# Optimization experiments

Measured on AMD Instinct MI355X. Metric: run time of the kernel, lower is better.

Reference implementation:

```python
"""Hybrid diffusion / flow-matching backbone: 2 interleaved layers over latent tokens with a context prefix.

Layer i uses token mixer (i mod 2): 0 = differential attention (Diff-Transformer) with 2-D axial rotary
positions on the latent grid; 1 = FNet-style Fourier mixing over 8 channel groups. Every layer is followed
by a dense SwiGLU FFN. Every sub-layer uses sandwich RMSNorm (pre and post) with adaLN shift/scale/gate from
SiLU(c) (latent tokens) or SiLU(c_ctx) (context tokens) through the layer's linear map.
Context tokens share the trunk weights, read only context tokens, carry no position; latent queries attend
in one softmax to all latent keys plus all context keys.

Inputs:  x (BATCH, SEQ, D_MODEL), c (BATCH, D_MODEL), ctx (BATCH, CTX_LEN, D_MODEL), c_ctx (D_MODEL,), weights.
Output:  latent stream (BATCH, SEQ, D_MODEL).
"""
import math
import jax, jax.numpy as jnp
from jax import lax

D_MODEL = 2048
BATCH = 4
SEQ = 4096
DEPTH = 2

GRID_W = 64
CTX_LEN = 256
N_MIXERS = 2
N_ATTN_LAYERS = (DEPTH + N_MIXERS - 1) // N_MIXERS
N_FOURIER_LAYERS = DEPTH // N_MIXERS
HEAD_DIM = 64
VALUE_DIM = 2 * HEAD_DIM
N_HEADS = D_MODEL // VALUE_DIM
Q_WIDTH = N_HEADS * 2 * HEAD_DIM
ATTN_WIDTH = N_HEADS * VALUE_DIM
ATTN_SCALE = HEAD_DIM ** -0.5
Q_BLOCK = 128
ROPE_THETA = 10000.0
ROPE_FREQS = HEAD_DIM // 4
FOURIER_GROUPS = 8
FOURIER_WIDTH = D_MODEL
FOURIER_GROUP_DIM = FOURIER_WIDTH // FOURIER_GROUPS
FFN_HIDDEN = ((8 * D_MODEL // 3 + 255) // 256) * 256
RMS_EPS = 1e-6


def rms_norm(x, g):
    xf = x.astype(jnp.float32)
    y = xf * lax.rsqrt(jnp.mean(xf * xf, axis=-1, keepdims=True) + RMS_EPS)
    return (y * g.astype(jnp.float32)).astype(x.dtype)


def ada_params(cond, w_mod, b_mod):
    m = jax.nn.silu(cond) @ w_mod + b_mod
    return jnp.split(m[..., None, :], 6, axis=-1)


def modulate(h, shift, scale):
    return h * (1.0 + scale) + shift


def axial_rope_tables(n_tokens):
    rows_count = n_tokens // GRID_W
    row = jnp.repeat(jnp.arange(rows_count), GRID_W)
    col = jnp.tile(jnp.arange(GRID_W), rows_count)
    inv_freq = ROPE_THETA ** (-jnp.arange(ROPE_FREQS, dtype=jnp.float32) / ROPE_FREQS)
    ang = jnp.stack([row[:, None] * inv_freq, col[:, None] * inv_freq], axis=1)
    return jnp.cos(ang), jnp.sin(ang)


def apply_axial_rope(x, cos, sin):
    xs = x.reshape(x.shape[:-1] + (2, 2, ROPE_FREQS))
    xa, xb = xs[..., 0, :], xs[..., 1, :]
    c = cos[None, :, None, None].astype(x.dtype)
    s = sin[None, :, None, None].astype(x.dtype)
    out = jnp.stack([xa * c - xb * s, xb * c + xa * s], axis=-2)
    return out.reshape(x.shape)


def diff_attention(h_lat, h_ctx, w_qkv, w_o, lam, subln_g, lambda_init, cos, sin, with_ctx_queries):
    B, N, _ = h_lat.shape
    Lc = h_ctx.shape[1]
    lf = lam.astype(jnp.float32)
    lam_full = jnp.exp(jnp.sum(lf[0] * lf[1])) - jnp.exp(jnp.sum(lf[2] * lf[3])) + lambda_init

    q_l, k_l, v_l = jnp.split(h_lat @ w_qkv, [Q_WIDTH, 2 * Q_WIDTH], axis=-1)
    q_l = apply_axial_rope(q_l.reshape(B, N, N_HEADS, 2, HEAD_DIM), cos, sin)
    k_l = apply_axial_rope(k_l.reshape(B, N, N_HEADS, 2, HEAD_DIM), cos, sin)
    v_l = v_l.reshape(B, N, N_HEADS, VALUE_DIM)
    k_c, v_c = jnp.split(h_ctx @ w_qkv[:, Q_WIDTH:], 2, axis=-1)
    k_c = k_c.reshape(B, Lc, N_HEADS, 2, HEAD_DIM)
    v_c = v_c.reshape(B, Lc, N_HEADS, VALUE_DIM)
    k_all = jnp.concatenate([k_l, k_c], axis=1)
    v_all = jnp.concatenate([v_l, v_c], axis=1)

    def attend(q, k, v):
        s = jnp.einsum('bqhcd,bkhcd->bhcqk', q, k).astype(jnp.float32) * ATTN_SCALE
        p = jax.nn.softmax(s, axis=-1)
        a = (p[:, :, 0] - lam_full * p[:, :, 1]).astype(v.dtype)
        o = jnp.einsum('bhqk,bkhe->bqhe', a, v)
        o = rms_norm(o, subln_g) * (1.0 - lambda_init)
        return o.reshape(o.shape[0], o.shape[1], ATTN_WIDTH)

    n_blocks = N // Q_BLOCK
    q_blocks = q_l.reshape(B, n_blocks, Q_BLOCK, N_HEADS, 2, HEAD_DIM).swapaxes(0, 1)
    o_l = lax.map(lambda qb: attend(qb, k_all, v_all), q_blocks)
    y_l = o_l.swapaxes(0, 1).reshape(B, N, ATTN_WIDTH) @ w_o
    y_c = None
    if with_ctx_queries:
        q_c = (h_ctx @ w_qkv[:, :Q_WIDTH]).reshape(B, Lc, N_HEADS, 2, HEAD_DIM)
        y_c = attend(q_c, k_c, v_c) @ w_o
    return y_l, y_c


def fourier_mix(h, w_in, w_out):
    B, N, _ = h.shape
    u = (h @ w_in).reshape(B, N, FOURIER_GROUPS, FOURIER_GROUP_DIM).astype(jnp.float32)
    f = jnp.fft.fft2(u, axes=(1, 3), norm='ortho').real
    return f.astype(h.dtype).reshape(B, N, FOURIER_WIDTH) @ w_out


def swiglu(h, w_gu, w_down):
    g, u = jnp.split(h @ w_gu, 2, axis=-1)
    return (jax.nn.silu(g) * u) @ w_down


def setup_inputs(seed: int = 0) -> dict:
    key = jax.random.key(seed)
    ks = jax.random.split(key, 16)
    nrm = jax.random.normal
    D = D_MODEL
    return {
        'x': nrm(ks[0], (BATCH, SEQ, D), jnp.float32),
        'c': nrm(ks[1], (BATCH, D), jnp.float32),
        'ctx': nrm(ks[2], (BATCH, CTX_LEN, D), jnp.float32),
        'c_ctx': nrm(ks[3], (D,), jnp.float32),
        'mod_w': nrm(ks[4], (DEPTH, D, 6 * D), jnp.float32) * (0.5 * D ** -0.5),
        'mod_b': 0.01 * nrm(ks[5], (DEPTH, 6 * D), jnp.float32),
        'norm_g': 1.0 + 0.05 * nrm(ks[6], (DEPTH, 4, D), jnp.float32),
        'ffn_w_gu': nrm(ks[7], (DEPTH, D, 2 * FFN_HIDDEN), jnp.float32) * D ** -0.5,
        'ffn_w_down': nrm(ks[8], (DEPTH, FFN_HIDDEN, D), jnp.float32) * FFN_HIDDEN ** -0.5,
        'attn_w_qkv': nrm(ks[9], (N_ATTN_LAYERS, D, 2 * Q_WIDTH + ATTN_WIDTH), jnp.float32) * D ** -0.5,
        'attn_w_o': nrm(ks[10], (N_ATTN_LAYERS, ATTN_WIDTH, D), jnp.float32) * ATTN_WIDTH ** -0.5,
        'attn_lambda': 0.1 * nrm(ks[11], (N_ATTN_LAYERS, 4, HEAD_DIM), jnp.float32),
        'attn_subln_g': 1.0 + 0.05 * nrm(ks[12], (N_ATTN_LAYERS, VALUE_DIM), jnp.float32),
        'four_w_in': nrm(ks[13], (N_FOURIER_LAYERS, D, FOURIER_WIDTH), jnp.float32) * D ** -0.5,
        'four_w_out': nrm(ks[14], (N_FOURIER_LAYERS, FOURIER_WIDTH, D), jnp.float32) * FOURIER_WIDTH ** -0.5,
    }


def reference(x, c, ctx, c_ctx, mod_w, mod_b, norm_g, ffn_w_gu, ffn_w_down, attn_w_qkv, attn_w_o,
              attn_lambda, attn_subln_g, four_w_in, four_w_out):
    n_tokens = x.shape[1]
    cos, sin = axial_rope_tables(n_tokens)
    x_c = ctx
    last_ctx_reader = max(i for i in range(DEPTH) if i % N_MIXERS == 0)
    for i in range(DEPTH):
        j = i // N_MIXERS
        is_attn = (i % N_MIXERS) == 0
        ctx_update = i < last_ctx_reader
        need_h_c = ctx_update or (is_attn and i <= last_ctx_reader)
        g = norm_g[i]
        sh1, sc1, gt1, sh2, sc2, gt2 = ada_params(c, mod_w[i], mod_b[i])
        h_l = modulate(rms_norm(x, g[0]), sh1, sc1)
        if need_h_c:
            csh1, csc1, cgt1, csh2, csc2, cgt2 = ada_params(c_ctx, mod_w[i], mod_b[i])
            h_c = modulate(rms_norm(x_c, g[0]), csh1, csc1)
        if is_attn:
            lambda_init = 0.8 - 0.6 * math.exp(-0.3 * i)
            y_l, y_c = diff_attention(h_l, h_c, attn_w_qkv[j], attn_w_o[j], attn_lambda[j], attn_subln_g[j],
                                      lambda_init, cos, sin, ctx_update)
        else:
            y_l = fourier_mix(h_l, four_w_in[j], four_w_out[j])
            y_c = fourier_mix(h_c, four_w_in[j], four_w_out[j]) if ctx_update else None
        x = x + gt1 * rms_norm(y_l, g[1])
        x = x + gt2 * rms_norm(swiglu(modulate(rms_norm(x, g[2]), sh2, sc2), ffn_w_gu[i], ffn_w_down[i]), g[3])
        if ctx_update:
            x_c = x_c + cgt1 * rms_norm(y_c, g[1])
            x_c = x_c + cgt2 * rms_norm(swiglu(modulate(rms_norm(x_c, g[2]), csh2, csc2), ffn_w_gu[i], ffn_w_down[i]), g[3])
    return x
```

## Files before the change

### kernel.hip

```cpp
#include <hip/hip_runtime.h>
#include <hip/hip_cooperative_groups.h>
#include <cstdio>
#include <cstdint>
namespace cg = cooperative_groups;

#define LAS __attribute__((address_space(3)))
typedef unsigned short bf16_t;
typedef short bf16x8 __attribute__((ext_vector_type(8)));
typedef short s16x4 __attribute__((ext_vector_type(4)));
typedef float f32x4 __attribute__((ext_vector_type(4)));
typedef float f32x2 __attribute__((ext_vector_type(2)));
typedef float f32x16 __attribute__((ext_vector_type(16)));
typedef unsigned u32x4 __attribute__((ext_vector_type(4)));
typedef unsigned u32x2 __attribute__((ext_vector_type(2)));

constexpr int D = 2048, NB = 4, SEQ = 4096, M = NB * SEQ, LC = 256, MC = NB * LC, MT = M + MC;
constexpr int NH = 16, HD = 64, VD = 128, NQKV = 6144, FF = 5632, NGU = 2 * FF, SK = SEQ + LC;
constexpr float RMS_EPS = 1e-6f;
constexpr float QSCALE = 0.125f * 1.4426950408889634f;

constexpr size_t MiB = 1u << 20;
constexpr size_t WS_ADA = 1 * MiB;
constexpr size_t WS_ROPE = 1 * MiB + 768 * 1024;
constexpr size_t WS_D1 = 2 * MiB;
// ... 131 lines not shown
#undef PG8_SB
#undef PG8_STAGE
#undef PG8_LDA
#undef PG8_LDB
#undef PG8_MMA
#undef PG8_WAIT_V
#undef PG8_WAIT_L
#undef PG8_BAR
#undef PG8_SCHED
}

struct SchedStd {
    int nM, nN, G, c, lda, ldb, ldc;
    __device__ __forceinline__ bool next(int i, Unit& u) const {
        const int L = i * G + c; if (L >= nM * nN) return false;
        swz_order(L, nM, nN, u.pm, u.pn);
        u.aoff = (size_t)u.pm * BM * lda * 2; u.boff = (size_t)u.pn * BM * ldb * 2; u.coff = (size_t)u.pm * BM * ldc + (size_t)u.pn * BM; return true;
    }
};
struct SchedQKV {
    int G, c;
    __device__ __forceinline__ bool next(int i, Unit& u) const {
        const int L = i * G + c; if (L >= 1536 + 64) return false;
        if (L < 1536) swz_order(L, 64, 24, u.pm, u.pn); else { const int l2 = L - 1536; u.pm = 64 + (l2 & 3); u.pn = 8 + (l2 >> 2); }
        u.aoff = (size_t)u.pm * BM * D * 2; u.boff = (size_t)u.pn * BM * D * 2; u.coff = 0; return true;
    }
};
struct SchedInT {
    int G, c;
    __device__ __forceinline__ bool next(int i, Unit& u) const {
        const int L = i * G + c; if (L >= 512) return false;
        swz_order(L, 8, 64, u.pm, u.pn);
        u.aoff = (size_t)u.pm * BM * D * 2; u.boff = (size_t)u.pn * BM * D * 2;
        u.coff = ((size_t)((u.pn >> 4) * D + u.pm * BM)) * SEQ + (u.pn & 15) * BM; return true;
    }
};
struct SchedCols {
    int G, c, nU, ldb;
    __device__ __forceinline__ bool next(int i, Unit& u) const {
        const int L = i * G + c; if (L >= nU) return false;
        size_t z = 0; asm volatile("" : "+s"(z));
        u.pm = 0; u.pn = L; u.aoff = z; u.boff = (size_t)L * BM * ldb * 2; u.coff = 0; return true;
    }
};
struct SchedChan {
    int G, c;
    __device__ __forceinline__ bool next(int i, Unit& u) const {
        const int L = i * G + c; if (L >= 512) return false;
        u.pm = L >> 3; u.pn = L & 7;
        size_t z = 0; asm volatile("" : "+s"(z));
        u.aoff = ((size_t)u.pm * BM * 4096 + u.pn * 512) * 2; u.boff = z; u.coff = (size_t)u.pm * BM * D + u.pn * BM; return true;
    }
};

struct EpiPlain {
    bf16_t* O; int ldc;
    __device__ __forceinline__ void operator()(const f32x4 (&acc)[2][2][4][2], const Unit& u, int wr, int wc, int fr, int fq) const {
        bf16_t* base = O + u.coff + (size_t)(wr * 64 + fr) * ldc + wc * 32 + 8 * fq;
#pragma unroll
        for (int ai = 0; ai < 2; ++ai)
#pragma unroll
            for (int m = 0; m < 4; ++m) { bf16_t* rowp = base + (size_t)(ai * HALF + m * 16) * ldc;
#pragma unroll
                for (int bj = 0; bj < 2; ++bj) { const f32x4 v0 = acc[ai][bj][m][0], v1 = acc[ai][bj][m][1];
                    u32x4 w; w.x = cvt_pk_bf16(v0[0], v0[1]); w.y = cvt_pk_bf16(v0[2], v0[3]); w.z = cvt_pk_bf16(v1[0], v1[1]); w.w = cvt_pk_bf16(v1[2], v1[3]);
                    *(u32x4*)(rowp + bj * HALF) = w; } }
    }
};
struct EpiSwiGLU {
    bf16_t* O;
    __device__ __forceinline__ void operator()(const f32x4 (&acc)[2][2][4][2], const Unit& u, int wr, int wc, int fr, int fq) const {
        bf16_t* base = O + (size_t)(u.pm * BM + wr * 64 + fr) * FF + u.pn * 128 + wc * 32 + 8 * fq;
#pragma unroll
        for (int ai = 0; ai < 2; ++ai)
#pragma unroll
            for (int m = 0; m < 4; ++m) { bf16_t* rowp = base + (size_t)(ai * HALF + m * 16) * FF;
                float o[8];
#pragma unroll
                for (int n = 0; n < 2; ++n)
#pragma unroll
                    for (int j = 0; j < 4; ++j) { const float gv = acc[ai][0][m][n][j], uv = acc[ai][1][m][n][j];
                        o[n * 4 + j] = gv * uv * __builtin_amdgcn_rcpf(1.f + __builtin_amdgcn_exp2f(-1.4426950408889634f * gv)); }
                u32x4 w; w.x = cvt_pk_bf16(o[0], o[1]); w.y = cvt_pk_bf16(o[2], o[3]); w.z = cvt_pk_bf16(o[4], o[5]); w.w = cvt_pk_bf16(o[6], o[7]);
                *(u32x4*)rowp = w; }
    }
};
struct EpiFft1 {
    bf16_t* A2; const f32x2* tw;
    __device__ __forceinline__ void operator()(const f32x4 (&acc)[2][2][4][2], const Unit& u, int wr, int wc, int fr, int fq) const {
#pragma unroll
        for (int bj = 0; bj < 2; ++bj) { const int gcol = u.pn * 8 + 4 * bj + wc, b = gcol >> 11, col = gcol & 2047;
#pragma unroll
            for (int m = 0; m < 4; ++m) { const int k1 = 16 * m + fr; float re[8], im[8];
#pragma unroll
                for (int n = 0; n < 2; ++n)
#pragma unroll
                    for (int j = 0; j < 4; ++j) { const int r = 2 * (8 * fq + 4 * n + j) + wr; const f32x2 t = tw[k1 * r];
                        const float ar = acc[0][bj][m][n][j], ai = acc[1][bj][m][n][j];
                        re[n * 4 + j] = ar * t.x + ai * t.y; im[n * 4 + j] = ai * t.x - ar * t.y; }
                bf16_t* dst = A2 + (((size_t)(b * 32 + (k1 >> 1)) * D + col) * 256) + (k1 & 1) * 128 + wr * 32 + 8 * fq;
                u32x4 w; w.x = cvt_pk_bf16(re[0], re[1]); w.y = cvt_pk_bf16(re[2], re[3]); w.z = cvt_pk_bf16(re[4], re[5]); w.w = cvt_pk_bf16(re[6], re[7]);
                *(u32x4*)dst = w;
                w.x = cvt_pk_bf16(im[0], im[1]); w.y = cvt_pk_bf16(im[2], im[3]); w.z = cvt_pk_bf16(im[4], im[5]); w.w = cvt_pk_bf16(im[6], im[7]);
                *(u32x4*)(dst + 64) = w; } }
    }
};
struct EpiFft2 {
    bf16_t* X;
    __device__ __forceinline__ void operator()(const f32x4 (&acc)[2][2][4][2], const Unit& u, int wr, int wc, int fr, int fq) const {
        const int bk = u.pn >> 3, b = bk >> 5, k1p = bk & 31, gq = u.pn & 7;
#pragma unroll
        for (int ai = 0; ai < 2; ++ai)
#pragma unroll
            for (int m = 0; m < 4; ++m) { const int k2 = 16 * m + fr, tok = b * SEQ + 2 * k1p + ai + 64 * k2;
                bf16_t* rowp = X + (size_t)tok * 4096 + gq * 512 + wr * 256 + wc * 32 + 8 * fq;
#pragma unroll
                for (int bj = 0; bj < 2; ++bj) { const f32x4 v0 = acc[ai][bj][m][0], v1 = acc[ai][bj][m][1];
                    u32x4 w; w.x = cvt_pk_bf16(v0[0], v0[1]); w.y = cvt_pk_bf16(v0[2], v0[3]); w.z = cvt_pk_bf16(v1[0], v1[1]); w.w = cvt_pk_bf16(v1[2], v1[3]);
                    *(u32x4*)(rowp + bj * HALF) = w; } }
    }
};
struct EpiQKV {
    bf16_t *Q, *K, *V; const float* rope;
    __device__ __forceinline__ void operator()(const f32x4 (&acc)[2][2][4][2], const Unit& u, int wr, int wc, int fr, int fq) const {
        const int sec = u.pn >> 3, h0 = (u.pn & 7) * 2;
        const bool latent = u.pm < 64;
        const int b = latent ? (u.pm >> 4) : (u.pm - 64);
        const int tok0 = (latent ? (u.pm & 15) * 256 : SEQ) + wr * 64 + fr;
        const int cm = wc >> 1, axis = wc & 1;
#pragma unroll
        for (int ai = 0; ai < 2; ++ai)
#pragma unroll
            for (int m = 0; m < 4; ++m) {
                const int tok = tok0 + ai * HALF + m * 16;
                f32x4 c4 = {1.f, 1.f, 1.f, 1.f}, s4 = {0.f, 0.f, 0.f, 0.f};
                if (sec < 2 && latent) { const int pos = axis ? (tok & 63) : (tok >> 6); c4 = *(const f32x4*)(rope + pos * 16 + 4 * fq); s4 = *(const f32x4*)(rope + 1024 + pos * 16 + 4 * fq); }
#pragma unroll
                for (int bj = 0; bj < 2; ++bj) {
                    const int h = h0 + bj;
                    f32x4 v0 = acc[ai][bj][m][0], v1 = acc[ai][bj][m][1];
                    bf16_t* dst;
                    if (sec < 2) {
                        const f32x4 a = v0 * c4 - v1 * s4, bb = v1 * c4 + v0 * s4; v0 = a; v1 = bb;
                        if (sec == 0) { v0 = v0 * QSCALE; v1 = v1 * QSCALE; dst = Q + ((size_t)(((b * NH + h) * 2 + cm) * SEQ + tok)) * HD + axis * 32 + 8 * fq; }
                        else dst = K + ((size_t)(((b * NH + h) * 2 + cm) * SK + tok)) * HD + axis * 32 + 8 * fq;
                    } else dst = V + ((size_t)((b * NH + h) * SK + tok)) * VD + wc * 32 + 8 * fq;
                    u32x4 w; w.x = cvt_pk_bf16(v0[0], v0[1]); w.y = cvt_pk_bf16(v0[2], v0[3]); w.z = cvt_pk_bf16(v1[0], v1[1]); w.w = cvt_pk_bf16(v1[2], v1[3]);
                    *(u32x4*)dst = w;
                }
            }
    }
};
}

namespace att {
constexpr int NT = SK / 64;
constexpr int PD = 3, NS = PD + 1;
constexpr int KSL = 16384, VSL = 16384;
constexpr int KR = 0, VR = NS * KSL;
constexpr int XCH = 0, OST = 65536, SUBG = 132 * 1024, LAMO = SUBG + 512;
static_assert(VR + NS * VSL <= SUBG, "attention rings overlap the constants");
constexpr float THR = 8.f;
__device__ __forceinline__ float xmax(float v) { auto rr = __builtin_amdgcn_permlane32_swap(__float_as_uint(v), __float_as_uint(v), false, false); return fmaxf(__uint_as_float(rr[0]), __uint_as_float(rr[1])); }
__device__ __forceinline__ float xsum(float v) { auto rr = __builtin_amdgcn_permlane32_swap(__float_as_uint(v), __float_as_uint(v), false, false); return __uint_as_float(rr[0]) + __uint_as_float(rr[1]); }
#define MX3(a, b, c) __builtin_fmaxf(__builtin_fmaxf((a), (b)), (c))

__device__ __forceinline__ void attn_unit(int b, int h, int qb, const bf16_t* Q, const bf16_t* K, const bf16_t* V, bf16_t* O, LAS unsigned char* lds) {
    int tid = threadIdx.x; asm volatile("" : "+v"(tid));
    const int lane = tid & 63, r32 = lane & 31, hi = lane >> 5; const int wid = __builtin_amdgcn_readfirstlane(tid >> 6);
    const int cm = wid >> 2, wq = wid & 3;
    const bf16_t* Qp = Q + ((size_t)(((b * NH + h) * 2 + cm) * SEQ + qb * 128 + wq * 32 + r32)) * HD + hi * 8;
    const int kkey = tid >> 3;
    const bf16_t* K0g = K + ((size_t)((b * NH + h) * 2) * SK) * HD + (size_t)kkey * HD + (((tid & 7) ^ ((kkey >> 1) & 7)) * 8);
    const bf16_t* K1g = K0g + (size_t)SK * HD;
    const bf16_t* Vg0 = V + (size_t)((b * NH + h) * SK) * VD + (size_t)((((tid >> 6) & 3) * 16) + ((tid >> 2) & 15)) * VD + (tid >> 8) * 32 + (tid & 3) * 8;
    const bf16_t* Vg1 = Vg0 + 64;
    const unsigned wbase = (unsigned)wid * 1024u;
    const unsigned lds_base = (unsigned)(size_t)lds;
#define GLDS16(gsrc, ldsoff) do { unsigned keep_; const unsigned dst_ = (unsigned)__builtin_amdgcn_readfirstlane((int)(lds_base + (ldsoff))); \
        asm volatile("s_mov_b32 %0, m0\n\ts_mov_b32 m0, %2\n\ts_nop 0\n\tglobal_load_lds_dwordx4 %1, off\n\ts_mov_b32 m0, %0" : "=&s"(keep_) : "v"(gsrc), "s"(dst_) : "memory"); } while (0)
#define ATT_DMAK(t, sl) do { const size_t ko_ = (size_t)(t) * 64 * HD; \
        GLDS16(K0g + ko_, KR + (sl) * KSL + wbase); GLDS16(K1g + ko_, KR + (sl) * KSL + 8192 + wbase); } while (0)
#define ATT_DMAV(t, sl) do { const size_t vo_ = (size_t)(t) * 64 * VD; \
        GLDS16(Vg0 + vo_, VR + (sl) * VSL + wbase); GLDS16(Vg1 + vo_, VR + (sl) * VSL + 8192 + wbase); } while (0)
#define ATT_WAITBAR(N) do { asm volatile("s_waitcnt vmcnt(%0)" :: "n"(N) : "memory"); __builtin_amdgcn_s_barrier(); } while (0)
    ATT_DMAK(0, 0);
#pragma unroll
    for (int j = 0; j < PD; ++j) { ATT_DMAV(j, j); ATT_DMAK(j + 1, j + 1); }
    bf16x8 qr[4];
#pragma unroll
    for (int d0 = 0; d0 < 4; ++d0) qr[d0] = *(const bf16x8*)(Qp + d0 * 16);
    f32x16 o[4];
#pragma unroll
    for (int e = 0; e < 4; ++e) o[e] = (f32x16){};
    float mrun = -1e30f, lsum = 0.f;
    int kro4[4];
#pragma unroll
    for (int d0 = 0; d0 < 4; ++d0) kro4[d0] = cm * 8192 + r32 * 128 + (((2 * d0 + hi) ^ ((r32 >> 1) & 7)) * 16);
    const int vro = VR + ((lane >> 4) & 1) * 32 + (lane & 3) * 8 + (4 * hi + ((lane & 15) >> 2)) * 64;
#define ATT_QK(P0, P1, so) do { P0 = (f32x16){}; P1 = (f32x16){}; _Pragma("unroll") for (int d0 = 0; d0 < 4; ++d0) { \
        const bf16x8 k0_ = *(const LAS bf16x8*)(lds + (so) + kro4[d0]); const bf16x8 k1_ = *(const LAS bf16x8*)(lds + (so) + kro4[d0] + 4096); \
        P0 = __builtin_amdgcn_mfma_f32_32x32x16_bf16(k0_, qr[d0], P0, 0, 0, 0); P1 = __builtin_amdgcn_mfma_f32_32x32x16_bf16(k1_, qr[d0], P1, 0, 0, 0); } } while (0)
    f32x16 pA0, pA1, pB0, pB1;
    ATT_WAITBAR(4 * PD);
    ATT_QK(pA0, pA1, KR);
    float mxc;
    { float a_ = -1e30f;
#pragma unroll
      for (int j = 0; j < 16; ++j) a_ = MX3(a_, pA0[j], pA1[j]);
      mxc = xmax(a_); }
    ATT_WAITBAR(4 * (PD - 1));
    int sl0 = 0, sl1 = 1;
#define SBAR() __builtin_amdgcn_sched_barrier(0)
#define VTR(ks, eb, half) __builtin_bit_cast(s16x4, __builtin_amdgcn_ds_read_tr16_b64_v4i16((LAS s16x4*)(lds + sl0 * VSL + vro + (eb) * 4096 + (ks) * 1024 + (half) * 512)))
#define ATT_STEP(P0, P1, N0, N1, t) do { \
        if (__any(mxc > mrun + THR)) { const float mn_ = fmaxf(mrun, mxc), al_ = __builtin_amdgcn_exp2f(mrun - mn_); mrun = mn_; lsum *= al_; \
            _Pragma("unroll") for (int e = 0; e < 4; ++e) _Pragma("unroll") for (int i = 0; i < 16; ++i) o[e][i] *= al_; } \
        SBAR(); \
        ATT_DMAK((t) + 1 + PD, sl0); ATT_DMAV((t) + PD, (sl0 == 0 ? NS - 1 : sl0 - 1)); \
        bf16x8 kf_[8]; \
        _Pragma("unroll") for (int d0 = 0; d0 < 4; ++d0) { kf_[2 * d0] = *(const LAS bf16x8*)(lds + KR + sl1 * KSL + kro4[d0]); kf_[2 * d0 + 1] = *(const LAS bf16x8*)(lds + KR + sl1 * KSL + kro4[d0] + 4096); } \
        s16x4 vl_[4][4], vh_[4][4]; \
        _Pragma("unroll") for (int eb = 0; eb < 4; ++eb) { vl_[0][eb] = VTR(0, eb, 0); vh_[0][eb] = VTR(0, eb, 1); } \
        SBAR(); \
        N0 = (f32x16){}; N1 = (f32x16){}; \
        float ls_ = 0.f; unsigned w0_[8], w1_[8]; \
        _Pragma("unroll") for (int i = 0; i < 8; ++i) { \
            if ((i & 1) == 0) N0 = __builtin_amdgcn_mfma_f32_32x32x16_bf16(kf_[i], qr[i >> 1], N0, 0, 0, 0); \
            else              N1 = __builtin_amdgcn_mfma_f32_32x32x16_bf16(kf_[i], qr[i >> 1], N1, 0, 0, 0); \
            P0[2 * i] = __builtin_amdgcn_exp2f(P0[2 * i] - mrun); P0[2 * i + 1] = __builtin_amdgcn_exp2f(P0[2 * i + 1] - mrun); \
            P1[2 * i] = __builtin_amdgcn_exp2f(P1[2 * i] - mrun); P1[2 * i + 1] = __builtin_amdgcn_exp2f(P1[2 * i + 1] - mrun); \
            ls_ += (P0[2 * i] + P0[2 * i + 1]) + (P1[2 * i] + P1[2 * i + 1]); \
            w0_[i] = cvt_pk_bf16(P0[2 * i], P0[2 * i + 1]); w1_[i] = cvt_pk_bf16(P1[2 * i], P1[2 * i + 1]); \
            SBAR(); } \
        lsum += ls_; \
        bf16x8 pa_[4]; \
        pa_[0] = __builtin_bit_cast(bf16x8, (u32x4){w0_[0], w0_[1], w0_[2], w0_[3]}); pa_[1] = __builtin_bit_cast(bf16x8, (u32x4){w0_[4], w0_[5], w0_[6], w0_[7]}); \
        pa_[2] = __builtin_bit_cast(bf16x8, (u32x4){w1_[0], w1_[1], w1_[2], w1_[3]}); pa_[3] = __builtin_bit_cast(bf16x8, (u32x4){w1_[4], w1_[5], w1_[6], w1_[7]}); \
        float mxn_ = -1e30f; \
        _Pragma("unroll") for (int ks = 0; ks < 4; ++ks) { \
            _Pragma("unroll") for (int eb = 0; eb < 4; ++eb) { \
                const bf16x8 vf_ = (bf16x8){vl_[ks][eb][0], vl_[ks][eb][1], vl_[ks][eb][2], vl_[ks][eb][3], vh_[ks][eb][0], vh_[ks][eb][1], vh_[ks][eb][2], vh_[ks][eb][3]}; \
                o[eb] = __builtin_amdgcn_mfma_f32_32x32x16_bf16(vf_, pa_[ks], o[eb], 0, 0, 0); \
                if (ks < 3) { vl_[ks + 1][eb] = VTR(ks + 1, eb, 0); vh_[ks + 1][eb] = VTR(ks + 1, eb, 1); } \
                mxn_ = MX3(mxn_, N0[ks * 4 + eb], N1[ks * 4 + eb]); \
                SBAR(); } } \
        mxc = xmax(mxn_); \
        SBAR(); \
        asm volatile("s_waitcnt vmcnt(%0) lgkmcnt(0)" :: "n"(4 * (PD - 1)) : "memory"); __builtin_amdgcn_s_barrier(); \
        SBAR(); \
        sl0 = sl1; sl1 = (sl1 == NS - 1) ? 0 : sl1 + 1; \
    } while (0)
    for (int t = 0; t < NT; t += 2) {
        ATT_STEP(pA0, pA1, pB0, pB1, t);
        ATT_STEP(pB0, pB1, pA0, pA1, t + 1);
    }
    asm volatile("s_waitcnt vmcnt(0)" ::: "memory"); __builtin_amdgcn_s_barrier();
#undef SBAR
#undef VTR
#undef ATT_STEP
#undef ATT_QK
#undef ATT_DMAK
#undef GLDS16
#undef ATT_DMAV
#undef ATT_WAITBAR
    const float linv = 1.f / xsum(lsum);
    LAS float* xch = (LAS float*)(lds + XCH) + wq * 64 * 64 + lane;
    if (cm == 1) {
#pragma unroll
        for (int e = 0; e < 4; ++e)
#pragma unroll
            for (int i = 0; i < 16; ++i) xch[(e * 16 + i) * 64] = o[e][i] * linv;
    }
    __syncthreads();
    if (cm == 0) {
        const float lam = *(const LAS float*)(lds + LAMO);
        float ss = 0.f;
#pragma unroll
        for (int e = 0; e < 4; ++e)
#pragma unroll
            for (int i = 0; i < 16; ++i) { const float v = o[e][i] * linv - lam * xch[(e * 16 + i) * 64]; o[e][i] = v; ss += v * v; }
        ss = xsum(ss);
        const float rn = __builtin_amdgcn_rsqf(ss * (1.f / VD) + RMS_EPS);
        const LAS float* sg = (const LAS float*)(lds + SUBG);
        LAS unsigned char* stg = lds + OST + wq * (32 * 272);
#pragma unroll
        for (int e = 0; e < 4; ++e)
#pragma unroll
            for (int i4 = 0; i4 < 4; ++i4) { const int e0 = 32 * e + 8 * i4 + 4 * hi;
                const f32x4 g4 = *(const LAS f32x4*)(sg + e0);
                u32x2 w; w.x = cvt_pk_bf16(o[e][4 * i4] * rn * g4[0], o[e][4 * i4 + 1] * rn * g4[1]); w.y = cvt_pk_bf16(o[e][4 * i4 + 2] * rn * g4[2], o[e][4 * i4 + 3] * rn * g4[3]);
                *(LAS u32x2*)(stg + r32 * 272 + e0 * 2) = w; }
        asm volatile("s_waitcnt lgkmcnt(0)" ::: "memory");
        bf16_t* Ow = O + ((size_t)(b * SEQ + qb * 128 + wq * 32)) * D + h * VD;
#pragma unroll
        for (int it = 0; it < 8; ++it) { const int id = it * 64 + lane, row = id >> 4, ch = id & 15;
            const u32x4 v = *(const LAS u32x4*)(stg + row * 272 + ch * 16);
            *(u32x4*)(Ow + (size_t)row * D + ch * 8) = v; }
    }
    __syncthreads();
}
}

#ifndef PH_MASK
#define PH_MASK 0xFFFFFFu
#endif
#ifndef REP_ATT
#define REP_ATT 1
#endif
#ifndef REP_P0
#define REP_P0 1
#endif
#define PH(k) if constexpr ((PH_MASK >> (k)) & 1u)
struct Args {
    const float *x, *c, *ctx, *c_ctx, *mod_w, *mod_b, *norm_g, *w_gu, *w_dn, *w_qkv, *w_o, *lam, *subg, *w_in, *w_out;
    float* out; unsigned char* ws;
};

__device__ __forceinline__ void transpose_item(const float* W, int K, int Nsrc, int Ndst, bf16_t* WT, int mode, LAS float* scr, int item, int lane) {
    const int nblk = Ndst / 32, kb = item / nblk, nb = item % nblk, k0 = 64 * kb, n0 = 32 * nb, i = lane & 31;
    int src;
    if (mode == 1 && n0 < 4096) src = n0 + ((i >> 2) & 1) * 16 + ((i >> 3) & 3) * 4 + (i & 3);
    else if (mode == 2) { const int tile = n0 >> 8, r0 = n0 & 255; src = (r0 < 128 ? tile * 128 + r0 : FF + tile * 128 + r0 - 128) + i; }
    else src = n0 + i;
#pragma unroll 8
    for (int q = 0; q < 32; ++q) { const int kk = 2 * q + (lane >> 5); scr[kk * 33 + i] = W[(size_t)(k0 + kk) * Nsrc + src]; }
    asm volatile("s_waitcnt lgkmcnt(0)" ::: "memory");
    const int c = lane & 7;
#pragma unroll
    for (int j = 0; j < 4; ++j) { const int n = (lane >> 3) + 8 * j; const LAS float* s = scr + (8 * c) * 33 + n;
        u32x4 o; o.x = cvt_pk_bf16(s[0 * 33], s[1 * 33]); o.y = cvt_pk_bf16(s[2 * 33], s[3 * 33]); o.z = cvt_pk_bf16(s[4 * 33], s[5 * 33]); o.w = cvt_pk_bf16(s[6 * 33], s[7 * 33]);
        *(u32x4*)(WT + (size_t)(n0 + n) * K + k0 + 8 * c) = o; }
    asm volatile("s_waitcnt lgkmcnt(0)" ::: "memory");
}

__device__ __forceinline__ void row_op(int lane, const bf16_t* y, const float* xin, const float* gate, const float* gy, float* xout,
                                       const float* gh, const float* sh, const float* sc, bf16_t* hb) {
    asm volatile("" : "+v"(lane));
    f32x4 v[8];
#pragma unroll
    for (int j = 0; j < 8; ++j) v[j] = *(const f32x4*)(xin + j * 256 + lane * 4);
    if (y) {
        u32x2 yw[8]; float ss = 0.f;
#pragma unroll
        for (int j = 0; j < 8; ++j) { yw[j] = *(const u32x2*)(y + j * 256 + lane * 4);
            const float a = bflo(yw[j].x), b = bfhi(yw[j].x), c = bflo(yw[j].y), d = bfhi(yw[j].y); ss += (a * a + b * b) + (c * c + d * d); }
        const float ry = __builtin_amdgcn_rsqf(wave_sum(ss) * (1.f / D) + RMS_EPS);
#pragma unroll
        for (int j = 0; j < 8; ++j) { const f32x4 g4 = *(const f32x4*)(gate + j * 256 + lane * 4), w4 = *(const f32x4*)(gy + j * 256 + lane * 4);
            const f32x4 yv = {bflo(yw[j].x), bfhi(yw[j].x), bflo(yw[j].y), bfhi(yw[j].y)};
            v[j] = v[j] + g4 * (yv * ry * w4); }
#pragma unroll
        for (int j = 0; j < 8; ++j) *(f32x4*)(xout + j * 256 + lane * 4) = v[j];
    }
    if (hb) {
        float ss = 0.f;
#pragma unroll
        for (int j = 0; j < 8; ++j) ss += (v[j].x * v[j].x + v[j].y * v[j].y) + (v[j].z * v[j].z + v[j].w * v[j].w);
        const float r = __builtin_amdgcn_rsqf(wave_sum(ss) * (1.f / D) + RMS_EPS);
#pragma unroll
        for (int j = 0; j < 8; ++j) { const f32x4 g4 = *(const f32x4*)(gh + j * 256 + lane * 4), s4 = *(const f32x4*)(sh + j * 256 + lane * 4), c4 = *(const f32x4*)(sc + j * 256 + lane * 4);
            const f32x4 hv = v[j] * r * g4 * (c4 + 1.f) + s4;
            u32x2 w; w.x = cvt_pk_bf16(hv.x, hv.y); w.y = cvt_pk_bf16(hv.z, hv.w);
            *(u32x2*)(hb + j * 256 + lane * 4) = w; }
    }
}

__global__ void __launch_bounds__(512, 2) fwd_megakernel(Args a) {
    extern __shared__ __attribute__((aligned(16))) unsigned char lds_raw[];
    LAS unsigned char* lds = (LAS unsigned char*)lds_raw;
    cg::grid_group grid = cg::this_grid();
    const int tid = threadIdx.x, lane = tid & 63, wave = __builtin_amdgcn_readfirstlane(tid >> 6);
    const int G = gridDim.x, bx = blockIdx.x;
    const int gw = bx * 8 + wave, NGW = G * 8;
#define WSB ({ unsigned char* _w = a.ws; asm volatile("" : "+s"(_w)); _w; })
#define ADA ((float*)(WSB + WS_ADA))
#define ROPE ((float*)(WSB + WS_ROPE))
#define D1T ((bf16_t*)(WSB + WS_D1))
#define D2T ((bf16_t*)(WSB + WS_D2))
#define CS2 ((bf16_t*)(WSB + WS_CS2))
#define TWT ((f32x2*)(WSB + WS_TW))
#define Wqkv ((bf16_t*)(WSB + WS_WQKV))
#define Wo ((bf16_t*)(WSB + WS_WO))
#define Win ((bf16_t*)(WSB + WS_WIN))
#define Wout ((bf16_t*)(WSB + WS_WOUT))
#define Wgu ((bf16_t*)(WSB + WS_WGU))
#define Wdn ((bf16_t*)(WSB + WS_WDN))
#define HB ((bf16_t*)(WSB + WS_HB))
#define YB ((bf16_t*)(WSB + WS_YB))
#define Qb ((bf16_t*)(WSB + WS_Q))
#define Kb ((bf16_t*)(WSB + WS_K))
#define Vb ((bf16_t*)(WSB + WS_V))
#define Ob ((bf16_t*)(WSB + WS_O))
#define HID ((bf16_t*)(WSB + WS_HID))
#define Ub ((bf16_t*)(WSB + WS_U))
#define A2b ((bf16_t*)(WSB + WS_A2))
#define Xb ((bf16_t*)(WSB + WS_X))
#define Fb ((bf16_t*)(WSB + WS_F))

    for (int rep0 = 0; rep0 < REP_P0; ++rep0) {
        LAS float* sl = (LAS float*)(lds + 69632);
        LAS float* red = (LAS float*)lds;
        if (bx < 192) {
            for (int i = tid; i < 5 * D; i += 512) { const float cv = (i < 4 * D) ? a.c[i] : a.c_ctx[i - 4 * D]; sl[i] = silu_f(cv); }
            __syncthreads();
            for (int it = bx; it < 192; it += G) {
                const int layer = it / 96, n0 = (it % 96) * 128;
                const float* wp = a.mod_w + (size_t)layer * D * 6 * D + (size_t)(wave * 256) * 6 * D + n0 + lane * 2;
                float ac[5][2];
#pragma unroll
                for (int r = 0; r < 5; ++r) { ac[r][0] = 0.f; ac[r][1] = 0.f; }
#pragma unroll 8
                for (int k = 0; k < 256; ++k) { const f32x2 w = *(const f32x2*)(wp + (size_t)k * 6 * D);
#pragma unroll
                    for (int r = 0; r < 5; ++r) { const float s = sl[r * D + wave * 256 + k]; ac[r][0] += s * w.x; ac[r][1] += s * w.y; } }
#pragma unroll
                for (int r = 0; r < 5; ++r) { red[(wave * 5 + r) * 128 + lane * 2] = ac[r][0]; red[(wave * 5 + r) * 128 + lane * 2 + 1] = ac[r][1]; }
                __syncthreads();
                for (int i = tid; i < 5 * 128; i += 512) { const int r = i >> 7, cc = i & 127; float s = a.mod_b[layer * 6 * D + n0 + cc];
#pragma unroll
                    for (int w = 0; w < 8; ++w) s += red[(w * 5 + r) * 128 + cc];
                    ADA[(size_t)(layer * 5 + r) * 6 * D + n0 + cc] = s; }
                __syncthreads();
            }
        }
        __syncthreads();
        LAS float* scr = (LAS float*)(lds + wave * 8704);
        constexpr int I_QKV = 32 * 192, I_SQ = 32 * 64, I_GU = 32 * 352, I_DN = 88 * 64;
        constexpr int NITEMS = I_QKV + 3 * I_SQ + 2 * I_GU + 2 * I_DN;
        for (int it = gw; it < NITEMS; it += NGW) {
            int r = it;
            if (r < I_QKV) { transpose_item(a.w_qkv, D, NQKV, NQKV, Wqkv, 1, scr, r, lane); continue; } r -= I_QKV;
            if (r < I_SQ) { transpose_item(a.w_o, D, D, D, Wo, 0, scr, r, lane); continue; } r -= I_SQ;
            if (r < I_SQ) { transpose_item(a.w_in, D, D, D, Win, 0, scr, r, lane); continue; } r -= I_SQ;
            if (r < I_SQ) { transpose_item(a.w_out, D, D, D, Wout, 0, scr, r, lane); continue; } r -= I_SQ;
            if (r < 2 * I_GU) { const int l = r / I_GU; transpose_item(a.w_gu + (size_t)l * D * NGU, D, NGU, NGU, Wgu + (size_t)l * NGU * D, 2, scr, r % I_GU, lane); continue; } r -= 2 * I_GU;
            { const int l = r / I_DN; transpose_item(a.w_dn + (size_t)l * FF * D, FF, D, D, Wdn + (size_t)l * D * FF, 0, scr, r % I_DN, lane); }
        }
        const int gt = bx * 512 + tid, NGT = G * 512;
        if (gt < 1024) { const int pos = gt >> 4, f = gt & 15; const float inv = powf(10000.f, -(float)f / 16.f); const float ang = (float)pos * inv;
            ROPE[gt] = cosf(ang); ROPE[1024 + gt] = sinf(ang); }
        for (int i = gt; i < 256 * 128; i += NGT) { const int m = i >> 7, k = i & 127, part = m >> 7, rp = (m >> 6) & 1, k1 = m & 63, rp2 = k >> 6, aa = k & 63;
            float sv, cv; sincospif((float)((k1 * aa) & 63) * (1.f / 32.f), &sv, &cv); const float v = (rp == rp2) ? (part ? -sv : cv) * 0.125f : 0.f;
            D1T[i] = (bf16_t)(cvt_pk_bf16(v, v) & 0xffffu); }
        for (int i = gt; i < 256 * 256; i += NGT) { const int m = i >> 8, k = i & 255, kp = m >> 7, po = (m >> 6) & 1, k2 = m & 63, kp2 = k >> 7, part = (k >> 6) & 1, rp = (k >> 5) & 1, r = 2 * (k & 31) + rp;
            float sv, cv; sincospif((float)((k2 * r) & 63) * (1.f / 32.f), &sv, &cv);
            const float v = (kp == kp2) ? (po == 0 ? (part == 0 ? cv : sv) : (part == 0 ? -sv : cv)) * 0.125f : 0.f;
            D2T[i] = (bf16_t)(cvt_pk_bf16(v, v) & 0xffffu); }
        for (int i = gt; i < 256 * 512; i += NGT) { const int kc = i >> 9, k = i & 511, part = k >> 8, cc = k & 255;
            float sv, cv; sincospif((float)((kc * cc) & 255) * (1.f / 128.f), &sv, &cv); const float v = (part ? sv : cv) * (1.f / 16.f);
            CS2[i] = (bf16_t)(cvt_pk_bf16(v, v) & 0xffffu); }
        for (int i = gt; i < 4096; i += NGT) { float sv, cv; sincospif((float)i * (1.f / 2048.f), &sv, &cv); TWT[i] = (f32x2){cv, sv}; }
    }
    grid.sync();

    for (int row = gw; row < MT; row += NGW) {
        const bool lat = row < M; const int r = lat ? (row >> 12) : 4;
        const float* xin = lat ? a.x + (size_t)row * D : a.ctx + (size_t)(row - M) * D;
        const float* ad = ADA + (size_t)r * 6 * D;
        row_op(lane, nullptr, xin, nullptr, nullptr, nullptr, a.norm_g, ad, ad + D, HB + (size_t)row * D);
    }
    grid.sync();

    PH(0) { pg8::Gemm g{HB, Wqkv, D, D, D}; pg8::SchedQKV S{G, bx}; pg8::EpiQKV E{Qb, Kb, Vb, ROPE};
      pg8::gemm_phase(lds, g, S, E); }
    grid.sync();

    {
        if (tid < 128) ((LAS float*)(lds + att::SUBG))[tid] = a.subg[tid] * 0.8f;
        if (wave == 0) { const float p01 = wave_sum(a.lam[lane] * a.lam[64 + lane]), p23 = wave_sum(a.lam[128 + lane] * a.lam[192 + lane]);
            if (lane == 0) *(LAS float*)(lds + att::LAMO) = expf(p01) - expf(p23) + 0.2f; }
        __syncthreads();
        for (int rep = 0; rep < REP_ATT; ++rep)
        if (G == 256) { for (int i = 0; i < 8; ++i) { const int bh = (bx & 7) * 8 + i, qb = bx >> 3; att::attn_unit(bh >> 4, bh & 15, qb, Qb, Kb, Vb, Ob, lds); } }
        else { for (int u = bx; u < 2048; u += G) { const int bh = u >> 5, qb = u & 31; att::attn_unit(bh >> 4, bh & 15, qb, Qb, Kb, Vb, Ob, lds); } }
    }
    grid.sync();

    PH(1) { pg8::Gemm g{Ob, Wo, D, D, D}; pg8::SchedStd S{64, 8, G, bx, D, D, D}; pg8::EpiPlain E{YB, D}; pg8::gemm_phase(lds, g, S, E); }
    grid.sync();

    for (int row = gw; row < M; row += NGW) { const float* ad = ADA + (size_t)(row >> 12) * 6 * D;
        row_op(lane, YB + (size_t)row * D, a.x + (size_t)row * D, ad + 2 * D, a.norm_g + D, a.out + (size_t)row * D, a.norm_g + 2 * D, ad + 3 * D, ad + 4 * D, HB + (size_t)row * D); }
    grid.sync();

    PH(2) { pg8::Gemm g{HB, Wgu, D, D, D}; pg8::SchedStd S{64, 44, G, bx, D, D, 0}; pg8::EpiSwiGLU E{HID}; pg8::gemm_phase(lds, g, S, E); }
    grid.sync();
    PH(3) { pg8::Gemm g{HID, Wdn, FF, FF, FF}; pg8::SchedStd S{64, 8, G, bx, FF, FF, D}; pg8::EpiPlain E{YB, D}; pg8::gemm_phase(lds, g, S, E); }
    grid.sync();

    for (int row = gw; row < M; row += NGW) { const float* ad = ADA + (size_t)(row >> 12) * 6 * D; const float* ad1 = ADA + (size_t)(5 + (row >> 12)) * 6 * D;
        row_op(lane, YB + (size_t)row * D, a.out + (size_t)row * D, ad + 5 * D, a.norm_g + 3 * D, a.out + (size_t)row * D, a.norm_g + 4 * D, ad1, ad1 + D, HB + (size_t)((row & ~4095) + (row & 63) * 64 + ((row & 4095) >> 6)) * D); }
    grid.sync();

    PH(4) { pg8::Gemm g{Win, HB, D, D, D}; pg8::SchedInT S{G, bx}; pg8::EpiPlain E{Ub, SEQ}; pg8::gemm_phase(lds, g, S, E); }
    grid.sync();
    PH(5) { pg8::Gemm g{D1T, Ub, 128, 128, 128}; pg8::SchedCols S{G, bx, 1024, 128}; pg8::EpiFft1 E{A2b, TWT}; pg8::gemm_phase(lds, g, S, E); }
    grid.sync();
    PH(6) { pg8::Gemm g{D2T, A2b, 256, 256, 256}; pg8::SchedCols S{G, bx, 1024, 256}; pg8::EpiFft2 E{Xb}; pg8::gemm_phase(lds, g, S, E); }
    grid.sync();
    PH(10) { pg8::Gemm g{Xb, CS2, 4096, 512, 512}; pg8::SchedChan S{G, bx}; pg8::EpiPlain E{Fb, D}; pg8::gemm_phase(lds, g, S, E); }
    grid.sync();
    PH(7) { pg8::Gemm g{Fb, Wout, D, D, D}; pg8::SchedStd S{64, 8, G, bx, D, D, D}; pg8::EpiPlain E{YB, D}; pg8::gemm_phase(lds, g, S, E); }
    grid.sync();

    for (int row = gw; row < M; row += NGW) { const float* ad = ADA + (size_t)(5 + (row >> 12)) * 6 * D; const float* ng = a.norm_g + 4 * D;
        row_op(lane, YB + (size_t)row * D, a.out + (size_t)row * D, ad + 2 * D, ng + D, a.out + (size_t)row * D, ng + 2 * D, ad + 3 * D, ad + 4 * D, HB + (size_t)row * D); }
    grid.sync();

    PH(8) { pg8::Gemm g{HB, Wgu + (size_t)NGU * D, D, D, D}; pg8::SchedStd S{64, 44, G, bx, D, D, 0}; pg8::EpiSwiGLU E{HID}; pg8::gemm_phase(lds, g, S, E); }
    grid.sync();
    PH(9) { pg8::Gemm g{HID, Wdn + (size_t)D * FF, FF, FF, FF}; pg8::SchedStd S{64, 8, G, bx, FF, FF, D}; pg8::EpiPlain E{YB, D}; pg8::gemm_phase(lds, g, S, E); }
    grid.sync();

    for (int row = gw; row < M; row += NGW) { const float* ad = ADA + (size_t)(5 + (row >> 12)) * 6 * D; const float* ng = a.norm_g + 4 * D;
        row_op(lane, YB + (size_t)row * D, a.out + (size_t)row * D, ad + 5 * D, ng + 3 * D, a.out + (size_t)row * D, nullptr, nullptr, nullptr, nullptr); }
}

extern "C" void kernel_launch(void* const* d_in, const int* in_sizes, int n_in, void* d_out, int out_size, void* d_ws, size_t ws_size, hipStream_t stream) {
    static int grid = 0;
    if (grid == 0) {
        if (n_in != 15 || in_sizes[0] != M * D || out_size != M * D || ws_size < WS_END) {
            fprintf(stderr, "kernel_launch: unexpected shapes / workspace (n_in %d, in0 %d, out %d, ws %zu, need %zu)\n", n_in, n_in > 0 ? in_sizes[0] : -1, out_size, ws_size, (size_t)WS_END);
            grid = -1; return; }
        int dev = 0, cus = 0, per_cu = 0;
        hipGetDevice(&dev);
        hipDeviceGetAttribute(&cus, hipDeviceAttributeMultiprocessorCount, dev);
        if (hipFuncSetAttribute((const void*)fwd_megakernel, hipFuncAttributeMaxDynamicSharedMemorySize, LDS_BYTES) != hipSuccess) { fprintf(stderr, "kernel_launch: hipFuncSetAttribute failed\n"); grid = -1; return; }
        hipOccupancyMaxActiveBlocksPerMultiprocessor(&per_cu, (const void*)fwd_megakernel, 512, LDS_BYTES);
        if (per_cu < 1) { fprintf(stderr, "kernel_launch: occupancy query says %d blocks per CU\n", per_cu); per_cu = 1; }
        (void)hipGetLastError();
        grid = cus * 1;
    }
    if (grid < 0) return;
    Args a{};
    a.x = (const float*)d_in[0]; a.c = (const float*)d_in[1]; a.ctx = (const float*)d_in[2]; a.c_ctx = (const float*)d_in[3];
    a.mod_w = (const float*)d_in[4]; a.mod_b = (const float*)d_in[5]; a.norm_g = (const float*)d_in[6]; a.w_gu = (const float*)d_in[7]; a.w_dn = (const float*)d_in[8];
    a.w_qkv = (const float*)d_in[9]; a.w_o = (const float*)d_in[10]; a.lam = (const float*)d_in[11]; a.subg = (const float*)d_in[12]; a.w_in = (const float*)d_in[13]; a.w_out = (const float*)d_in[14];
    a.out = (float*)d_out; a.ws = (unsigned char*)d_ws;
    void* args[] = {&a};
    hipError_t e = hipLaunchCooperativeKernel((const void*)fwd_megakernel, dim3(grid), dim3(512), args, LDS_BYTES, stream);
    if (e != hipSuccess) fprintf(stderr, "cooperative launch failed: %s (grid %d)\n", hipGetErrorString(e), grid);
}
```

Baseline: 4.653 ms.

## Replace cooperative grid.sync with hierarchical per-XCD atomic barrier

Swaps most cooperative-groups grid syncs for a custom two-level barrier. Blocks first count arrivals per XCD (read from the hardware XCC id register), then one leader per XCD joins a top-level counter, and waiting blocks spin with sleep and a timeout escape. The aim is to cut cross-die atomic traffic and grid-sync latency across the many phase boundaries. It adds a host memset of the barrier words each launch and timeout fallbacks that could break synchronisation if they fire. It also adds REP_GU and REP_SYNC probe knobs, which default to leaving behaviour unchanged.

Measured after the change: 4.391 ms. -5.6%, faster.

```diff
diff --git a/kernel.hip b/kernel.hip
--- a/kernel.hip
+++ b/kernel.hip
@@ -457,11 +457,73 @@
 }
 }
 
+#define XB_TMO      128
+#define XB_XCNT(j)  (256  + 64 * (j))
+#define XB_XSUB(j)  (1280 + 64 * (j))
+#define XB_XGEN(j)  (2304 + 64 * (j))
+#define XB_TOP      3328
+#define XB_TOPGEN   3392
+#define XCD_BAR_WORDS 3456
+#define XB_SPIN_CAP (1u << 20)
+__device__ __forceinline__ unsigned xb_ld(unsigned* p)              { return __hip_atomic_load(p, __ATOMIC_RELAXED, __HIP_MEMORY_SCOPE_AGENT); }
+__device__ __forceinline__ unsigned xb_add(unsigned* p, unsigned v) { return __hip_atomic_fetch_add(p, v, __ATOMIC_RELAXED, __HIP_MEMORY_SCOPE_AGENT); }
+__device__ __forceinline__ unsigned xb_xcc_id() { return (unsigned)__builtin_amdgcn_s_getreg((3 << 11) | 20) & 0xFu; }
+#define XB_SPIN(cond, bar) do { unsigned _sp = 0; while (cond) { __builtin_amdgcn_s_sleep(1); \
+    if ((++_sp & 255u) == 0u) { if (xb_ld(&(bar)[XB_TMO])) break; if (_sp > XB_SPIN_CAP) { atomicAdd(&(bar)[XB_TMO], 1u); break; } } } } while (0)
+__device__ __forceinline__ void xcd_barrier_complete(unsigned* bar, unsigned x, unsigned& nloc, unsigned& nx) {
+    const unsigned G = gridDim.x;
+    unsigned sum, cnt, mine, sp = 0u;
+    for (;;) {
+        sum = 0u; cnt = 0u; mine = 0u;
+#pragma unroll
+        for (unsigned j = 0; j < 16; ++j) { const unsigned c = xb_ld(&bar[XB_XCNT(j)]); sum += c; cnt += (c > 0u) ? 1u : 0u; mine = (j == x) ? c : mine; }
+        if (sum == G) break;
+        __builtin_amdgcn_s_sleep(1);
+        if ((++sp & 255u) == 0u) { if (xb_ld(&bar[XB_TMO])) break; if (sp > XB_SPIN_CAP) { atomicAdd(&bar[XB_TMO], 1u); break; } }
+    }
+    nloc = mine > 0u ? mine : 1u; nx = cnt > 0u ? cnt : 1u;
+}
+__device__ __forceinline__ void xcd_barrier(unsigned* bar, volatile LAS unsigned* st) {
+    asm volatile("s_waitcnt vmcnt(0)" ::: "memory");
+    __syncthreads();
+    if (threadIdx.x == 0) {
+        const unsigned x = xb_xcc_id();
+        __builtin_amdgcn_s_waitcnt(0);
+        unsigned nloc = st[0], nx = st[1];
+        if (nloc == 0u) { xcd_barrier_complete(bar, x, nloc, nx); st[0] = nloc; st[1] = nx; }
+        const unsigned old = xb_add(&bar[XB_XSUB(x)], 1u);
+        const unsigned gen = old / nloc;
+        if (old + 1u == (gen + 1u) * nloc) {
+            __builtin_amdgcn_fence(__ATOMIC_RELEASE, "agent");
+            asm volatile("s_waitcnt vmcnt(0)" ::: "memory");
+            const unsigned og = xb_add(&bar[XB_TOP], 1u);
+            const unsigned tg = og / nx;
+            if (og + 1u == (tg + 1u) * nx) xb_add(&bar[XB_TOPGEN], 1u);
+            else XB_SPIN(xb_ld(&bar[XB_TOPGEN]) == tg, bar);
+            __builtin_amdgcn_fence(__ATOMIC_ACQUIRE, "agent");
+            xb_add(&bar[XB_XGEN(x)], 1u);
+            asm volatile("s_waitcnt vmcnt(0)" ::: "memory");
+        } else {
+            XB_SPIN(xb_ld(&bar[XB_XGEN(x)]) == gen, bar);
+            __builtin_amdgcn_fence(__ATOMIC_ACQUIRE, "agent");
+            asm volatile("s_waitcnt vmcnt(0)" ::: "memory");
+        }
+    }
+    __syncthreads();
+}
+constexpr int LDS_BARST = 140 * 1024;
+
 #ifndef PH_MASK
 #define PH_MASK 0xFFFFFFu
 #endif
 #ifndef REP_ATT
 #define REP_ATT 1
+#endif
+#ifndef REP_GU
+#define REP_GU 1
+#endif
+#ifndef REP_SYNC
+#define REP_SYNC 0
 #endif
 #ifndef REP_P0
 #define REP_P0 1
@@ -528,6 +590,10 @@
     const int tid = threadIdx.x, lane = tid & 63, wave = __builtin_amdgcn_readfirstlane(tid >> 6);
     const int G = gridDim.x, bx = blockIdx.x;
     const int gw = bx * 8 + wave, NGW = G * 8;
+    if (tid < 2) ((LAS unsigned*)(lds + LDS_BARST))[tid] = 0u;
+    if (tid == 0) (void)xb_add(&((unsigned*)a.ws)[XB_XCNT(xb_xcc_id())], 1u);
+    __syncthreads();
+#define GRID_BAR() xcd_barrier((unsigned*)WSB, (volatile LAS unsigned*)(lds + LDS_BARST))
 #define WSB ({ unsigned char* _w = a.ws; asm volatile("" : "+s"(_w)); _w; })
 #define ADA ((float*)(WSB + WS_ADA))
 #define ROPE ((float*)(WSB + WS_ROPE))
@@ -609,17 +675,18 @@
     }
     grid.sync();
 
+    for (int rs = 0; rs < REP_SYNC; ++rs) GRID_BAR();
     for (int row = gw; row < MT; row += NGW) {
         const bool lat = row < M; const int r = lat ? (row >> 12) : 4;
         const float* xin = lat ? a.x + (size_t)row * D : a.ctx + (size_t)(row - M) * D;
         const float* ad = ADA + (size_t)r * 6 * D;
         row_op(lane, nullptr, xin, nullptr, nullptr, nullptr, a.norm_g, ad, ad + D, HB + (size_t)row * D);
     }
-    grid.sync();
+    GRID_BAR();
 
     PH(0) { pg8::Gemm g{HB, Wqkv, D, D, D}; pg8::SchedQKV S{G, bx}; pg8::EpiQKV E{Qb, Kb, Vb, ROPE};
       pg8::gemm_phase(lds, g, S, E); }
-    grid.sync();
+    GRID_BAR();
 
     {
         if (tid < 128) ((LAS float*)(lds + att::SUBG))[tid] = a.subg[tid] * 0.8f;
@@ -630,43 +697,44 @@
         if (G == 256) { for (int i = 0; i < 8; ++i) { const int bh = (bx & 7) * 8 + i, qb = bx >> 3; att::attn_unit(bh >> 4, bh & 15, qb, Qb, Kb, Vb, Ob, lds); } }
         else { for (int u = bx; u < 2048; u += G) { const int bh = u >> 5, qb = u & 31; att::attn_unit(bh >> 4, bh & 15, qb, Qb, Kb, Vb, Ob, lds); } }
     }
-    grid.sync();
+    GRID_BAR();
 
     PH(1) { pg8::Gemm g{Ob, Wo, D, D, D}; pg8::SchedStd S{64, 8, G, bx, D, D, D}; pg8::EpiPlain E{YB, D}; pg8::gemm_phase(lds, g, S, E); }
-    grid.sync();
+    GRID_BAR();
 
     for (int row = gw; row < M; row += NGW) { const float* ad = ADA + (size_t)(row >> 12) * 6 * D;
         row_op(lane, YB + (size_t)row * D, a.x + (size_t)row * D, ad + 2 * D, a.norm_g + D, a.out + (size_t)row * D, a.norm_g + 2 * D, ad + 3 * D, ad + 4 * D, HB + (size_t)row * D); }
-    grid.sync();
-
+    GRID_BAR();
+
+    for (int repg = 0; repg < REP_GU; ++repg)
     PH(2) { pg8::Gemm g{HB, Wgu, D, D, D}; pg8::SchedStd S{64, 44, G, bx, D, D, 0}; pg8::EpiSwiGLU E{HID}; pg8::gemm_phase(lds, g, S, E); }
-    grid.sync();
+    GRID_BAR();
     PH(3) { pg8::Gemm g{HID, Wdn, FF, FF, FF}; pg8::SchedStd S{64, 8, G, bx, FF, FF, D}; pg8::EpiPlain E{YB, D}; pg8::gemm_phase(lds, g, S, E); }
-    grid.sync();
+    GRID_BAR();
 
     for (int row = gw; row < M; row += NGW) { const float* ad = ADA + (size_t)(row >> 12) * 6 * D; const float* ad1 = ADA + (size_t)(5 + (row >> 12)) * 6 * D;
         row_op(lane, YB + (size_t)row * D, a.out + (size_t)row * D, ad + 5 * D, a.norm_g + 3 * D, a.out + (size_t)row * D, a.norm_g + 4 * D, ad1, ad1 + D, HB + (size_t)((row & ~4095) + (row & 63) * 64 + ((row & 4095) >> 6)) * D); }
-    grid.sync();
+    GRID_BAR();
 
     PH(4) { pg8::Gemm g{Win, HB, D, D, D}; pg8::SchedInT S{G, bx}; pg8::EpiPlain E{Ub, SEQ}; pg8::gemm_phase(lds, g, S, E); }
-    grid.sync();
+    GRID_BAR();
     PH(5) { pg8::Gemm g{D1T, Ub, 128, 128, 128}; pg8::SchedCols S{G, bx, 1024, 128}; pg8::EpiFft1 E{A2b, TWT}; pg8::gemm_phase(lds, g, S, E); }
-    grid.sync();
+    GRID_BAR();
     PH(6) { pg8::Gemm g{D2T, A2b, 256, 256, 256}; pg8::SchedCols S{G, bx, 1024, 256}; pg8::EpiFft2 E{Xb}; pg8::gemm_phase(lds, g, S, E); }
-    grid.sync();
+    GRID_BAR();
     PH(10) { pg8::Gemm g{Xb, CS2, 4096, 512, 512}; pg8::SchedChan S{G, bx}; pg8::EpiPlain E{Fb, D}; pg8::gemm_phase(lds, g, S, E); }
-    grid.sync();
+    GRID_BAR();
     PH(7) { pg8::Gemm g{Fb, Wout, D, D, D}; pg8::SchedStd S{64, 8, G, bx, D, D, D}; pg8::EpiPlain E{YB, D}; pg8::gemm_phase(lds, g, S, E); }
-    grid.sync();
+    GRID_BAR();
 
     for (int row = gw; row < M; row += NGW) { const float* ad = ADA + (size_t)(5 + (row >> 12)) * 6 * D; const float* ng = a.norm_g + 4 * D;
         row_op(lane, YB + (size_t)row * D, a.out + (size_t)row * D, ad + 2 * D, ng + D, a.out + (size_t)row * D, ng + 2 * D, ad + 3 * D, ad + 4 * D, HB + (size_t)row * D); }
-    grid.sync();
+    GRID_BAR();
 
     PH(8) { pg8::Gemm g{HB, Wgu + (size_t)NGU * D, D, D, D}; pg8::SchedStd S{64, 44, G, bx, D, D, 0}; pg8::EpiSwiGLU E{HID}; pg8::gemm_phase(lds, g, S, E); }
-    grid.sync();
+    GRID_BAR();
     PH(9) { pg8::Gemm g{HID, Wdn + (size_t)D * FF, FF, FF, FF}; pg8::SchedStd S{64, 8, G, bx, FF, FF, D}; pg8::EpiPlain E{YB, D}; pg8::gemm_phase(lds, g, S, E); }
-    grid.sync();
+    GRID_BAR();
 
     for (int row = gw; row < M; row += NGW) { const float* ad = ADA + (size_t)(5 + (row >> 12)) * 6 * D; const float* ng = a.norm_g + 4 * D;
         row_op(lane, YB + (size_t)row * D, a.out + (size_t)row * D, ad + 5 * D, ng + 3 * D, a.out + (size_t)row * D, nullptr, nullptr, nullptr, nullptr); }
@@ -688,6 +756,7 @@
         grid = cus * 1;
     }
     if (grid < 0) return;
+    if (hipMemsetAsync(d_ws, 0, 16384, stream) != hipSuccess) { fprintf(stderr, "kernel_launch: hipMemsetAsync of the barrier words failed\n"); return; }
     Args a{};
     a.x = (const float*)d_in[0]; a.c = (const float*)d_in[1]; a.ctx = (const float*)d_in[2]; a.c_ctx = (const float*)d_in[3];
     a.mod_w = (const float*)d_in[4]; a.mod_b = (const float*)d_in[5]; a.norm_g = (const float*)d_in[6]; a.w_gu = (const float*)d_in[7]; a.w_dn = (const float*)d_in[8];
```
